# Kernel optimization log

Measured on AMD Instinct MI355X. Metric: run time of the kernel, lower is better.

The kernel has to match this reference:

```python
"""Two consecutive layers of a hybrid post-norm (DeepNorm) decoder trunk.

Each layer has two sub-layers:
  1. Token mixing: a single combined input projection of the normalised residual stream
     whose columns are partitioned into (a) an RWKV-7 time-mixing group (8 heads x 64,
     generalized delta-rule state with data-dependent decay and vector-valued in-context
     learning rate), (b) a DeepSeek-V3-style multi-head latent attention group (8 heads,
     low-rank q and kv latents, decoupled shared rotary key), and (c) two per-channel
     sigmoid gates (one per branch). Each branch is projected to D_MODEL, the branches are
     merged as sigmoid(g_rwkv)*y_rwkv + sigmoid(g_mla)*y_mla, then one output projection.
  2. Channel mixing: gated MLP with a causal depthwise convolution (width 3) between the
     up-projection and the SiLU gate.
Both sub-layers use x <- LayerNorm(alpha*x + f(x)), alpha = (2*DEPTH)**0.25.
16 learned meta tokens are prepended before the first layer and dropped from the output.

Inputs:  x (BATCH, SEQ, D_MODEL) float32, meta tokens (16, D_MODEL), per-layer weights
         stacked along a leading DEPTH axis.
Output:  (BATCH, SEQ, D_MODEL)
"""
import jax, jax.numpy as jnp
from jax import lax
import numpy as np

D_MODEL = 1024
BATCH = 16
SEQ = 4096
DEPTH = 2

N_META = 16

HEAD_DIM = 64
RWKV_HEADS = 8
RWKV_WIDTH = RWKV_HEADS * HEAD_DIM
DECAY_LORA = 64
ICLR_LORA = 64
GATE_LORA = 160
GN_EPS = 64e-5

MLA_HEADS = 8
QK_NOPE_DIM = 64
QK_ROPE_DIM = 32
V_HEAD_DIM = 64
Q_LORA_RANK = 256
KV_LORA_RANK = 256
ROPE_THETA = 10000.0
ATTN_BLOCK = 128
MLA_WIDTH = MLA_HEADS * V_HEAD_DIM

D_FF = 2816
CONV_WIDTH = 3

N_BRANCHES = 2
RWKV_COLS = 3 * RWKV_WIDTH + DECAY_LORA + ICLR_LORA + GATE_LORA
MLA_COLS = Q_LORA_RANK + KV_LORA_RANK + QK_ROPE_DIM
GATE_COLS = N_BRANCHES * D_MODEL
IN_COLS = RWKV_COLS + MLA_COLS + GATE_COLS

DEEPNORM_ALPHA = float((2 * DEPTH) ** 0.25)
DEEPNORM_BETA = float((8 * DEPTH) ** -0.25)
LN_EPS = 1e-5
RMS_EPS = 1e-6


def _layer_norm(x, g, b):
    xf = x.astype(jnp.float32)
    mu = jnp.mean(xf, axis=-1, keepdims=True)
    var = jnp.mean(jnp.square(xf - mu), axis=-1, keepdims=True)
    return ((xf - mu) * lax.rsqrt(var + LN_EPS) * g + b).astype(x.dtype)


def _rms_norm(x, g):
    xf = x.astype(jnp.float32)
    return (xf * lax.rsqrt(jnp.mean(jnp.square(xf), axis=-1, keepdims=True) + RMS_EPS) * g).astype(x.dtype)


def _shift(x, n):
    return jnp.pad(x, ((0, 0), (n, 0), (0, 0)))[:, : x.shape[1]]


def _rope(x, pos):
    half = x.shape[-1] // 2
    inv_freq = ROPE_THETA ** (-jnp.arange(half, dtype=jnp.float32) / half)
    ang = pos.astype(jnp.float32)[:, None] * inv_freq[None, :]
    cos = jnp.cos(ang)[None, :, None, :]
    sin = jnp.sin(ang)[None, :, None, :]
    x1 = x[..., :half].astype(jnp.float32)
    x2 = x[..., half:].astype(jnp.float32)
    return jnp.concatenate([x1 * cos - x2 * sin, x1 * sin + x2 * cos], axis=-1).astype(x.dtype)


def _wkv7_scan(r, decay, k, v, kk, a):
    B, T, H, N = r.shape

    def step(S, inp):
        r_t, w_t, k_t, v_t, kk_t, a_t = inp
        s_kk = jnp.einsum('bhvk,bhk->bhv', S, kk_t)
        S = (S * w_t[:, :, None, :]
             - s_kk[..., :, None] * (kk_t * a_t)[:, :, None, :]
             + v_t[..., :, None] * k_t[:, :, None, :])
        y_t = jnp.einsum('bhvk,bhk->bhv', S, r_t)
        return S, y_t

    xs = tuple(jnp.moveaxis(t, 1, 0) for t in (r, decay, k, v, kk, a))
    S0 = jnp.zeros((B, H, N, N), dtype=r.dtype)
    _, y = lax.scan(step, S0, xs)
    return jnp.moveaxis(y, 0, 1)


def _rwkv7_mix(p, mu, w0, w_lora_up, a0, a_lora_up, g_lora_up, k_k, k_a, r_k, lnx_g, lnx_b):
    B, T, _ = p.shape
    p = p + (_shift(p, 1) - p) * mu
    splits = np.cumsum([RWKV_WIDTH, RWKV_WIDTH, RWKV_WIDTH, DECAY_LORA, ICLR_LORA]).tolist()
    r, k, v, wd, ad, gd = jnp.split(p, splits, axis=-1)
    w_raw = -jax.nn.softplus(-(w0 + jnp.tanh(wd) @ w_lora_up)) - 0.5
    decay = jnp.exp(-jnp.exp(w_raw.astype(jnp.float32))).astype(p.dtype)
    a = jax.nn.sigmoid(a0 + ad @ a_lora_up)
    g = jax.nn.sigmoid(gd) @ g_lora_up

    def heads(t):
        return t.reshape(B, T, RWKV_HEADS, HEAD_DIM)

    kk = heads(k * k_k).astype(jnp.float32)
    kk = (kk / jnp.maximum(jnp.sqrt(jnp.sum(kk * kk, axis=-1, keepdims=True)), 1e-12)).astype(p.dtype)
    k = k * (1.0 + (a - 1.0) * k_a)
    r_h, k_h, v_h, a_h, w_h = heads(r), heads(k), heads(v), heads(a), heads(decay)
    y = _wkv7_scan(r_h, w_h, k_h, v_h, kk, a_h)
    yf = y.astype(jnp.float32)
    ym = jnp.mean(yf, axis=-1, keepdims=True)
    yv = jnp.mean(jnp.square(yf - ym), axis=-1, keepdims=True)
    yn = ((yf - ym) * lax.rsqrt(yv + GN_EPS)).reshape(B, T, RWKV_WIDTH) * lnx_g + lnx_b
    yn = yn.astype(p.dtype)
    bonus = (jnp.sum(r_h * k_h * r_k, axis=-1, keepdims=True) * v_h).reshape(B, T, RWKV_WIDTH)
    return (yn + bonus) * g


def _causal_attention(q, k, v):
    T = q.shape[1]
    scale = 1.0 / float(np.sqrt(q.shape[-1]))
    bounds = [(0, N_META)] + [(s, min(s + ATTN_BLOCK, T)) for s in range(N_META, T, ATTN_BLOCK)]
    outs = []
    for s, e in bounds:
        sc = jnp.einsum('bqhd,bkhd->bhqk', q[:, s:e], k[:, :e],
                        preferred_element_type=jnp.float32) * scale
        causal = jnp.arange(e)[None, :] <= jnp.arange(s, e)[:, None]
        sc = jnp.where(causal[None, None], sc, -jnp.inf)
        probs = jax.nn.softmax(sc, axis=-1).astype(v.dtype)
        outs.append(jnp.einsum('bhqk,bkhd->bqhd', probs, v[:, :e]))
    return jnp.concatenate(outs, axis=1)


def _mla(p, pos, q_norm_g, w_uq, kv_norm_g, w_uk, w_uv):
    B, T, _ = p.shape
    cq, ckv, kr = jnp.split(p, [Q_LORA_RANK, Q_LORA_RANK + KV_LORA_RANK], axis=-1)
    q = (_rms_norm(cq, q_norm_g) @ w_uq).reshape(B, T, MLA_HEADS, QK_NOPE_DIM + QK_ROPE_DIM)
    q = jnp.concatenate([q[..., :QK_NOPE_DIM], _rope(q[..., QK_NOPE_DIM:], pos)], axis=-1)
    ckv = _rms_norm(ckv, kv_norm_g)
    k_nope = (ckv @ w_uk).reshape(B, T, MLA_HEADS, QK_NOPE_DIM)
    v = (ckv @ w_uv).reshape(B, T, MLA_HEADS, V_HEAD_DIM)
    k_rope = _rope(kr[:, :, None, :], pos)
    k = jnp.concatenate([k_nope, jnp.broadcast_to(k_rope, (B, T, MLA_HEADS, QK_ROPE_DIM))], axis=-1)
    return _causal_attention(q, k, v).reshape(B, T, MLA_WIDTH)


def _conv_ffn(x, w_up, conv_w, conv_b, w_down):
    u = x @ w_up
    u = sum(conv_w[CONV_WIDTH - 1 - j] * _shift(u, j) for j in range(CONV_WIDTH)) + conv_b
    gate, val = jnp.split(u, 2, axis=-1)
    return (jax.nn.silu(gate) * val) @ w_down


def setup_inputs(seed: int = 0) -> dict:
    key = jax.random.key(seed)
    ks = iter(list(jax.random.split(key, 48)))
    L = DEPTH
    beta = DEEPNORM_BETA

    def nrm(shape, scale):
        return scale * jax.random.normal(next(ks), shape, jnp.float32)

    def gain(shape):
        return 1.0 + nrm(shape, 0.02)

    def unif(shape, lo, hi):
        return jax.random.uniform(next(ks), shape, jnp.float32, lo, hi)

    return {
        'x': nrm((BATCH, SEQ, D_MODEL), 1.0),
        'meta_tokens': nrm((N_META, D_MODEL), 1.0),
        'ln_in_g': gain((D_MODEL,)),
        'ln_in_b': nrm((D_MODEL,), 0.02),
        'w_in': nrm((L, D_MODEL, IN_COLS), D_MODEL ** -0.5),
        'mu_shift': unif((L, RWKV_COLS), 0.0, 1.0),
        'w0': unif((L, RWKV_WIDTH), -5.0, 1.0),
        'w_lora_up': nrm((L, DECAY_LORA, RWKV_WIDTH), 0.1),
        'a0': nrm((L, RWKV_WIDTH), 0.5),
        'a_lora_up': nrm((L, ICLR_LORA, RWKV_WIDTH), 0.1),
        'g_lora_up': nrm((L, GATE_LORA, RWKV_WIDTH), GATE_LORA ** -0.5),
        'k_k': 0.85 + nrm((L, RWKV_WIDTH), 0.02),
        'k_a': gain((L, RWKV_WIDTH)),
        'r_k': nrm((L, RWKV_HEADS, HEAD_DIM), 0.1),
        'lnx_g': gain((L, RWKV_WIDTH)),
        'lnx_b': nrm((L, RWKV_WIDTH), 0.02),
        'q_norm_g': gain((L, Q_LORA_RANK)),
        'w_uq': nrm((L, Q_LORA_RANK, MLA_HEADS * (QK_NOPE_DIM + QK_ROPE_DIM)), Q_LORA_RANK ** -0.5),
        'kv_norm_g': gain((L, KV_LORA_RANK)),
        'w_uk': nrm((L, KV_LORA_RANK, MLA_HEADS * QK_NOPE_DIM), KV_LORA_RANK ** -0.5),
        'w_uv': nrm((L, KV_LORA_RANK, MLA_HEADS * V_HEAD_DIM), KV_LORA_RANK ** -0.5),
        'w_proj_rwkv': nrm((L, RWKV_WIDTH, D_MODEL), beta * RWKV_WIDTH ** -0.5),
        'w_proj_mla': nrm((L, MLA_WIDTH, D_MODEL), beta * MLA_WIDTH ** -0.5),
        'w_out': nrm((L, D_MODEL, D_MODEL), beta * D_MODEL ** -0.5),
        'ln1_g': gain((L, D_MODEL)),
        'ln1_b': nrm((L, D_MODEL), 0.02),
        'w_up': nrm((L, D_MODEL, 2 * D_FF), D_MODEL ** -0.5),
        'conv_w': nrm((L, CONV_WIDTH, 2 * D_FF), CONV_WIDTH ** -0.5),
        'conv_b': nrm((L, 2 * D_FF), 0.02),
        'w_down': nrm((L, D_FF, D_MODEL), beta * D_FF ** -0.5),
        'ln2_g': gain((L, D_MODEL)),
        'ln2_b': nrm((L, D_MODEL), 0.02),
    }


def reference(x, meta_tokens, ln_in_g, ln_in_b, w_in, mu_shift, w0, w_lora_up, a0, a_lora_up,
              g_lora_up, k_k, k_a, r_k, lnx_g, lnx_b, q_norm_g, w_uq, kv_norm_g, w_uk, w_uv,
              w_proj_rwkv, w_proj_mla, w_out, ln1_g, ln1_b, w_up, conv_w, conv_b, w_down,
              ln2_g, ln2_b):
    B = x.shape[0]
    meta = jnp.broadcast_to(meta_tokens[None].astype(x.dtype), (B, N_META, D_MODEL))
    h = jnp.concatenate([meta, x], axis=1)
    T = h.shape[1]
    pos = jnp.arange(T, dtype=jnp.int32)
    h = _layer_norm(h, ln_in_g, ln_in_b)
    for l in range(DEPTH):
        p = h @ w_in[l]
        p_rwkv, p_mla, p_gate = jnp.split(p, [RWKV_COLS, RWKV_COLS + MLA_COLS], axis=-1)
        y_rwkv = _rwkv7_mix(p_rwkv, mu_shift[l], w0[l], w_lora_up[l], a0[l], a_lora_up[l],
                            g_lora_up[l], k_k[l], k_a[l], r_k[l], lnx_g[l], lnx_b[l])
        y_mla = _mla(p_mla, pos, q_norm_g[l], w_uq[l], kv_norm_g[l], w_uk[l], w_uv[l])
        gate_rwkv, gate_mla = jnp.split(jax.nn.sigmoid(p_gate), N_BRANCHES, axis=-1)
        mixed = gate_rwkv * (y_rwkv @ w_proj_rwkv[l]) + gate_mla * (y_mla @ w_proj_mla[l])
        h = _layer_norm(DEEPNORM_ALPHA * h + mixed @ w_out[l], ln1_g[l], ln1_b[l])
        f = _conv_ffn(h, w_up[l], conv_w[l], conv_b[l], w_down[l])
        h = _layer_norm(DEEPNORM_ALPHA * h + f, ln2_g[l], ln2_b[l])
    return h[:, N_META:]
```

## Files before the change

### kernel.hip

```cpp
#include <hip/hip_runtime.h>
#include <hip/hip_cooperative_groups.h>
#include <cstdio>
#include <cstring>
namespace cg = cooperative_groups;

#ifndef PHMASK
#define PHMASK 0xFFFF
#endif
#ifndef PROBE_HOT
#define PROBE_HOT 0
#endif
#ifndef PROBE_FI
#define PROBE_FI 0
#endif
#ifndef REPMASK
#define REPMASK 0
#endif
typedef unsigned short u16;
using bf16x8 = __attribute__((ext_vector_type(8))) short;
using f32x4 = __attribute__((ext_vector_type(4))) float;

constexpr int B_ = 16, SEQ_ = 4096, NMETA_ = 16, T_ = 4112, M_ = B_ * T_, D_ = 1024;
constexpr int PC_ = 2368;
constexpr int PMLA_ = 1824, PKV_ = 2080, PKR_ = 2336;
constexpr int DFF_ = 2816;
constexpr float ALPHA_ = 1.4142135623730951f;

constexpr size_t OFF_H = 0;
constexpr size_t OFF_P = OFF_H + (size_t)M_ * 1024 * 4;
constexpr size_t OFF_DEC = OFF_P + (size_t)M_ * PC_ * 2;
constexpr size_t OFF_AA = OFF_DEC + (size_t)M_ * 512 * 4;
constexpr size_t OFF_GG = OFF_AA + (size_t)M_ * 512 * 2;
constexpr size_t OFF_Q = OFF_GG + (size_t)M_ * 512 * 2;
constexpr size_t OFF_W = OFF_Q + (size_t)M_ * 768 * 2;
constexpr size_t W_IN = 0;
constexpr size_t W_G = W_IN + (size_t)2432 * 1024;
constexpr size_t W_LW = W_G + (size_t)2048 * 1024;
constexpr size_t W_LA = W_LW + (size_t)512 * 64;
constexpr size_t W_LG = W_LA + (size_t)512 * 64;
constexpr size_t W_UQ = W_LG + (size_t)512 * 192;
constexpr size_t W_UK = W_UQ + (size_t)768 * 256;
constexpr size_t W_UV = W_UK + (size_t)512 * 256;
constexpr size_t W_PR = W_UV + (size_t)512 * 256;
constexpr size_t W_PM = W_PR + (size_t)1024 * 512;
constexpr size_t W_OUT = W_PM + (size_t)1024 * 512;
constexpr size_t W_UP = W_OUT + (size_t)1024 * 1024;
constexpr size_t W_DN = W_UP + (size_t)5632 * 1024;
constexpr size_t W_LAYER = W_DN + (size_t)1024 * 2816;
constexpr size_t OFF_ROPE = OFF_W + 2 * W_LAYER * 2;
constexpr size_t OFF_CTR = OFF_ROPE + (size_t)T_ * 16 * 8;
constexpr size_t OFF_ZERO = OFF_CTR + 256;
constexpr size_t OFF_BAR = OFF_ZERO + 8192;
constexpr size_t OFF_HB2 = OFF_BAR + 16384;
constexpr size_t WS_TOTAL = OFF_HB2 + (size_t)512 * 1024 * 2;
constexpr int HB_SPLIT = 65280;

struct Job { const float* src; u16* dst; int ld, c0, K, Kpad, Nv, Np, mode, tile0; };
struct Params {
  const float* in[32];
  float* out;
  char* ws;
  Job jobs[26];
  int nconv;
  int pad0;
};

__constant__ double ROPE_C[16] = {0.15915494309189535, 0.08949940160889101, 0.050329212104487035, 0.0283021958306234,
                                  0.015915494309189534, 0.008949940160889102, 0.005032921210448704, 0.00283021958306234,
                                  0.0015915494309189536, 0.0008949940160889102, 0.0005032921210448703, 0.00028302195830623395,
                                  0.00015915494309189535, 8.949940160889102e-05, 5.0329212104487035e-05, 2.8302195830623396e-05};

__device__ __forceinline__ int launder(int x) { asm volatile("" : "+v"(x)); return x; }
typedef __bf16 bf16x2_t __attribute__((ext_vector_type(2)));
typedef float f32x2_t __attribute__((ext_vector_type(2)));
__device__ __forceinline__ unsigned pk2(float a, float b) {
  f32x2_t v = {a, b};
  bf16x2_t r = __builtin_convertvector(v, bf16x2_t);
  return *(unsigned*)&r;
}
__device__ __forceinline__ u16 f2bf(float f) { return (u16)(pk2(f, 0.f) & 0xffffu); }
__device__ __forceinline__ float bf2f(unsigned h) { return __uint_as_float(h << 16); }
__device__ __forceinline__ float bflo(unsigned w) { return __uint_as_float(w << 16); }
__device__ __forceinline__ float bfhi(unsigned w) { return __uint_as_float(w & 0xffff0000u); }
__device__ __forceinline__ float sigmoidf_(float x) { return 1.0f / (1.0f + __expf(-x)); }

__device__ __forceinline__ int fresh_lane() { int x; asm volatile("v_mbcnt_lo_u32_b32 %0, -1, 0\n\tv_mbcnt_hi_u32_b32 %0, -1, %0" : "=v"(x)); return x; }
#define PHASE_TID const int tid = wave0 * 64 + fresh_lane(); const int lane = tid & 63, wave = tid >> 6; (void)lane; (void)wave;
template <int CTRL>
__device__ __forceinline__ float dppf(float x) {
  return __int_as_float(__builtin_amdgcn_update_dpp(0, __float_as_int(x), CTRL, 0xF, 0xF, true));
}
__device__ __forceinline__ float sum8(float x) {
  x += dppf<0xB1>(x);
  x += dppf<0x4E>(x);
  x += dppf<0x141>(x);
  return x;
}
__device__ __forceinline__ float sum16(float x) {
  x = sum8(x);
  x += dppf<0x140>(x);
  return x;
}
__device__ __forceinline__ float shx(float x, int lane, int o) {
  return __int_as_float(__builtin_amdgcn_ds_bpermute((lane ^ o) << 2, __float_as_int(x)));
}
__device__ __forceinline__ float wave_sum(float x, int lane) {
  x = sum16(x);
  x += shx(x, lane, 16);
  x += shx(x, lane, 32);
  return x;
}

constexpr int BM = 128, BN = 128, BK = 64, LDT = 64;
constexpr int SMEM_BYTES = 73728;

template <int MODE>
struct AL {
  const void* base;
  int ld;
  int row0;
  int t0;
  int kvalid;
  const float* mu;
  int fn;
  struct Raw { uint4 x, y; };
  __device__ __forceinline__ Raw fetch(int r, int k) const {
    Raw w;
    { unsigned z = (MODE == 3) ? (unsigned)launder(0) : 0u; w.x = make_uint4(z, z, z, z); w.y = w.x; }
    if (MODE == 0) {
      const float* p = (const float*)base + (size_t)(row0 + r) * ld + k;
      w.x = *(const uint4*)p;
      w.y = *(const uint4*)(p + 4);
    } else if (MODE == 1) {
      const u16* p = (const u16*)base + (size_t)(row0 + r) * ld + k;
      w.x = *(const uint4*)p;
    } else if (MODE == 4) {
      const float* p = (const float*)base + (size_t)(row0 + r) * ld + k;
      float4 a = *(const float4*)p, b = *(const float4*)(p + 4);
      w.x = make_uint4(pk2(a.x, a.y), pk2(a.z, a.w), pk2(b.x, b.y), pk2(b.z, b.w));
    } else if (MODE == 2) {
      int t = t0 + r;
      if (t >= 0 && t < T_) {
        const float* p = (const float*)base + (size_t)(row0 + t) * ld + k;
        w.x = *(const uint4*)p;
        w.y = *(const uint4*)(p + 4);
      }
    } else {
      int row = row0 + r;
      int t = row % T_;
      if (k < kvalid) {
        const u16* p = (const u16*)base + (size_t)row * ld + k;
        w.x = *(const uint4*)p;
        if (t > 0) w.y = *(const uint4*)(p - ld);
      }
    }
    return w;
  }
  __device__ __forceinline__ uint4 cvt(const Raw& w, int k) const {
    if (MODE == 0 || MODE == 2) {
      uint4 o;
      o.x = pk2(__uint_as_float(w.x.x), __uint_as_float(w.x.y));
      o.y = pk2(__uint_as_float(w.x.z), __uint_as_float(w.x.w));
      o.z = pk2(__uint_as_float(w.y.x), __uint_as_float(w.y.y));
      o.w = pk2(__uint_as_float(w.y.z), __uint_as_float(w.y.w));
      return o;
    } else if (MODE == 1 || MODE == 4) {
      return w.x;
    } else {
      if (k >= kvalid) { unsigned z = (unsigned)launder(0); return make_uint4(z, z, z, z); }
      unsigned cw[4] = {w.x.x, w.x.y, w.x.z, w.x.w};
      unsigned pw[4] = {w.y.x, w.y.y, w.y.z, w.y.w};
      unsigned ow[4];
#pragma unroll
      for (int e = 0; e < 4; e++) {
        float x0 = bflo(cw[e]), x1 = bfhi(cw[e]);
        float p0 = bflo(pw[e]), p1 = bfhi(pw[e]);
        float v0 = x0 + (p0 - x0) * mu[k + 2 * e];
        float v1 = x1 + (p1 - x1) * mu[k + 2 * e + 1];
        if (fn == 0) {
          v0 = 1.0f - 2.0f / (__expf(2.0f * v0) + 1.0f);
          v1 = 1.0f - 2.0f / (__expf(2.0f * v1) + 1.0f);
        } else if (fn == 2) {
          v0 = sigmoidf_(v0);
          v1 = sigmoidf_(v1);
        }
        ow[e] = pk2(v0, v1);
      }
      return make_uint4(ow[0], ow[1], ow[2], ow[3]);
    }
  }
};

template <int NI>
__device__ __forceinline__ void zero_acc(f32x4 (&acc)[4][NI]) {
#pragma unroll
  for (int i = 0; i < 4; i++)
#pragma unroll
    for (int j = 0; j < NI; j++) acc[i][j] = f32x4{0.f, 0.f, 0.f, 0.f};
}

#define REP4(X) X(0) X(1) X(2) X(3)
template <class ALT, int NI>
__device__ __forceinline__ void gemm_loop(f32x4 (&acc)[4][NI], const ALT& al, const u16* __restrict__ Bt, int ldb, int n0,
                                          int K, char* smem, const int tid) {
  const int lane = tid & 63, wave = tid >> 6;
  const int wr = wave >> 1, wc = wave & 1, fr = lane & 15, fq = lane >> 4;
  const int lr = tid >> 3, lk = (tid & 7) * 8, lsw = ((tid & 7) ^ (lr & 7)) * 8;
// ... 833 lines not shown
        float a[4], c[4];
        unpack4(cq, a);
        unpack4(ckv, c);
        float s1 = a[0] * a[0] + a[1] * a[1] + a[2] * a[2] + a[3] * a[3];
        float s2 = c[0] * c[0] + c[1] * c[1] + c[2] * c[2] + c[3] * c[3];
        s1 = wave_sum(s1, lane);
        s2 = wave_sum(s2, lane);
        float r1 = rsqrtf(s1 * (1.0f / 256.0f) + 1e-6f), r2 = rsqrtf(s2 * (1.0f / 256.0f) + 1e-6f);
        float4 g1 = *(const float4*)(qg + lane * 4), g2 = *(const float4*)(kvg + lane * 4);
        *(uint2*)(pr + PMLA_ + lane * 4) = make_uint2(pk2(a[0] * r1 * g1.x, a[1] * r1 * g1.y), pk2(a[2] * r1 * g1.z, a[3] * r1 * g1.w));
        *(uint2*)(pr + PKV_ + lane * 4) = make_uint2(pk2(c[0] * r2 * g2.x, c[1] * r2 * g2.y), pk2(c[2] * r2 * g2.z, c[3] * r2 * g2.w));
        if (lane < 16) {
          int t = row % T_;
          float x1 = bf2f(pr[PKR_ + lane]), x2 = bf2f(pr[PKR_ + 16 + lane]);
          float2 cs = ROPE[t * 16 + lane];
          pr[PKR_ + lane] = f2bf(x1 * cs.x - x2 * cs.y);
          pr[PKR_ + 16 + lane] = f2bf(x1 * cs.y + x2 * cs.x);
        }
      }
      const float* mu = p.in[5] + (size_t)l * 1824;
      for (int tile = blockIdx.x; tile < 514 * 12; tile += nblk) {
        int mt = tile / 12, sub = tile % 12, which = sub >> 2, nt = sub & 3;
        f32x4 acc[4][4];
        zero_acc(acc);
        ACC_COORDS
        if (which == 0) {
          AL<3> al{P + 1536, PC_, mt * 128, 0, 64, mu + 1536, 0};
          gemm_loop(acc, al, WL + W_LW, 64, nt * 128, 64, smem, tid);
          const float* w0 = p.in[6] + l * 512;
#pragma unroll
          for (int mi = 0; mi < 4; mi++)
#pragma unroll
            for (int ni = 0; ni < 4; ni++) {
              int col = nt * 128 + wc * 64 + ni * 16 + fr;
              float w0c = w0[col];
#pragma unroll
              for (int j = 0; j < 4; j++) {
                int row = mt * 128 + wr * 64 + mi * 16 + fq * 4 + j;
                float x = -(acc[mi][ni][j] + w0c);
                float sp = fmaxf(x, 0.f) + log1pf(__expf(-fabsf(x)));
                float wraw = -sp - 0.5f;
                DEC[(size_t)row * 512 + col] = __expf(-__expf(wraw));
              }
            }
        } else if (which == 1) {
          AL<3> al{P + 1600, PC_, mt * 128, 0, 64, mu + 1600, 1};
          gemm_loop(acc, al, WL + W_LA, 64, nt * 128, 64, smem, tid);
          const float* a0 = p.in[8] + l * 512;
#pragma unroll
          for (int mi = 0; mi < 4; mi++)
#pragma unroll
            for (int ni = 0; ni < 4; ni++) {
              int col = nt * 128 + wc * 64 + ni * 16 + fr;
              float a0c = a0[col];
#pragma unroll
              for (int j = 0; j < 4; j++) {
                int row = mt * 128 + wr * 64 + mi * 16 + fq * 4 + j;
                AA[(size_t)row * 512 + col] = f2bf(sigmoidf_(acc[mi][ni][j] + a0c));
              }
            }
        } else {
          AL<3> al{P + 1664, PC_, mt * 128, 0, 160, mu + 1664, 2};
          gemm_loop(acc, al, WL + W_LG, 192, nt * 128, 192, smem, tid);
#pragma unroll
          for (int mi = 0; mi < 4; mi++)
#pragma unroll
            for (int ni = 0; ni < 4; ni++) {
              int col = nt * 128 + wc * 64 + ni * 16 + fr;
#pragma unroll
              for (int j = 0; j < 4; j++) {
                int row = mt * 128 + wr * 64 + mi * 16 + fq * 4 + j;
                GG[(size_t)row * 512 + col] = f2bf(acc[mi][ni][j]);
              }
            }
        }
      }
    }
    }
    if (kph == 2) {
    PHASE_TID
    for (int it_ = 0; it_ * nblk < 257 * 14; it_++) {
      int mt, sub;
      if (!map_tile(it_, nblk, 257, 14, mt, sub)) continue;
      f32x4 acc[8][4];
      zero_acc8(acc);
      ACC_COORDS
      if (sub < 6) {
        ADma al{P + PMLA_, PC_, mt * 256, 0, ZERO, 0};
        gemm3(acc, al, WL + W_UQ, 256, sub * 128, 256, smem, tid);
#pragma unroll
        for (int mi = 0; mi < 8; mi++)
#pragma unroll
          for (int ni = 0; ni < 4; ni++) {
            int col = sub * 128 + wc * 64 + ni * 16 + fq * 4;
            int row = mt * 256 + wr * 128 + mi * 16 + fr;
            *(uint2*)(Q + (size_t)row * 768 + col) = make_uint2(pk2(acc[mi][ni][0], acc[mi][ni][1]), pk2(acc[mi][ni][2], acc[mi][ni][3]));
          }
      } else if (sub < 10) {
        int nt = sub - 6;
        ADma al{P + PKV_, PC_, mt * 256, 0, ZERO, 0};
        gemm3(acc, al, WL + W_UK, 256, nt * 128, 256, smem, tid);
#pragma unroll
        for (int mi = 0; mi < 8; mi++)
#pragma unroll
          for (int ni = 0; ni < 4; ni++) {
            int col = nt * 128 + wc * 64 + ni * 16 + fq * 4;
            int row = mt * 256 + wr * 128 + mi * 16 + fr;
            *(uint2*)(KN + (size_t)row * 512 + col) = make_uint2(pk2(acc[mi][ni][0], acc[mi][ni][1]), pk2(acc[mi][ni][2], acc[mi][ni][3]));
          }
      } else {
        int nt = sub - 10;
        ADma al{P + PKV_, PC_, mt * 256, 0, ZERO, 0};
        gemm3<4, false>(acc, al, WL + W_UV, 256, nt * 128, 256, smem, tid);
#pragma unroll
        for (int mi = 0; mi < 8; mi++)
#pragma unroll
          for (int ni = 0; ni < 4; ni++) {
            int col = nt * 128 + wc * 64 + ni * 16 + fr;
            int row = mt * 256 + wr * 128 + mi * 16 + fq * 4;
            int b = row / T_, t = row % T_;
            size_t o = ((size_t)(b * 512 + col)) * T_ + t;
            *(uint2*)(VT + o) = make_uint2(pk2(acc[mi][ni][0], acc[mi][ni][1]), pk2(acc[mi][ni][2], acc[mi][ni][3]));
          }
      }
    }
    }
    if (kph == 3) {
    PHASE_TID
    {
      const int xcd = blockIdx.x & 7, loc = blockIdx.x >> 3;
      const int total = 16 * 33;
      const bool scan_wg = (loc < 16), partner = (loc >= (nblk >> 4) && loc < (nblk >> 4) + 16);
      if (scan_wg) {
        scan_unit(p, l, xcd * 16 + loc, smem, launder(tid));
        __syncthreads();
      }
      if (!partner) {
        while (true) {
          if (tid == 0) s_unit = atomicAdd(&CTR[l * 8 + xcd], 1);
          __syncthreads();
          int v = s_unit;
          __syncthreads();
          if (v >= total) break;
          const int tidu = launder(tid);
          int g = v / 66, w = v - g * 66;
          attn_unit(p, xcd * 16 + g * 2 + (w & 1), 32 - (w >> 1), smem, tidu);
          __syncthreads();
        }
      }
    }
    }
    if (kph == 4) {
    PHASE_TID
    for (int it_ = 0; it_ * nblk < 257 * 16; it_++) {
      int mt, nt;
      if (!map_tile(it_, nblk, 257, 16, mt, nt)) continue;
      f32x4 acc[8][2];
      unsigned sg[8][2][2];
      ADma alh = ADma{(mt < 255) ? HB1 : HB2, 1024, (mt < 255) ? mt * 256 : mt * 256 - HB_SPLIT, 0, ZERO, 0};
      zero_acc8(acc);
      const int tid1 = launder(tid);
      gemm3(acc, alh, WL + W_G, 1024, nt * 64, 1024, smem, tid1);
#pragma unroll
      for (int mi = 0; mi < 8; mi++)
#pragma unroll
        for (int ni = 0; ni < 2; ni++) {
          sg[mi][ni][0] = pk2(sigmoidf_(acc[mi][ni][0]), sigmoidf_(acc[mi][ni][1]));
          sg[mi][ni][1] = pk2(sigmoidf_(acc[mi][ni][2]), sigmoidf_(acc[mi][ni][3]));
        }
      zero_acc8(acc);
      {
        ADma aly{YR, 512, mt * 256, 0, ZERO, 0};
        const int tid2 = launder(tid);
      gemm3(acc, aly, WL + W_PR, 512, nt * 64, 512, smem, tid2);
      }
{ const int tidq = launder(tid); const int lane = tidq & 63, wave = tidq >> 6; ACC_COORDS
#pragma unroll
      for (int mi = 0; mi < 8; mi++)
#pragma unroll
        for (int ni = 0; ni < 2; ni++) {
          int col = nt * 64 + wc * 32 + ni * 16 + fq * 4;
          int row = mt * 256 + wr * 128 + mi * 16 + fr;
          *(uint2*)(MIX + (size_t)row * 1024 + col) = make_uint2(pk2(bflo(sg[mi][ni][0]) * acc[mi][ni][0], bfhi(sg[mi][ni][0]) * acc[mi][ni][1]),
                                                                 pk2(bflo(sg[mi][ni][1]) * acc[mi][ni][2], bfhi(sg[mi][ni][1]) * acc[mi][ni][3]));
        }
      }
      zero_acc8(acc);
      const int tid3 = launder(tid);
      gemm3(acc, alh, WL + W_G, 1024, 1024 + nt * 64, 1024, smem, tid3);
#pragma unroll
      for (int mi = 0; mi < 8; mi++)
#pragma unroll
        for (int ni = 0; ni < 2; ni++) {
          sg[mi][ni][0] = pk2(sigmoidf_(acc[mi][ni][0]), sigmoidf_(acc[mi][ni][1]));
          sg[mi][ni][1] = pk2(sigmoidf_(acc[mi][ni][2]), sigmoidf_(acc[mi][ni][3]));
        }
      zero_acc8(acc);
      {
        ADma alm{P + PMLA_, PC_, mt * 256, 0, ZERO, 0};
        const int tid4 = launder(tid);
      gemm3(acc, alm, WL + W_PM, 512, nt * 64, 512, smem, tid4);
      }
{ const int tidq = launder(tid); const int lane = tidq & 63, wave = tidq >> 6; ACC_COORDS
#pragma unroll
      for (int mi = 0; mi < 8; mi++)
#pragma unroll
        for (int ni = 0; ni < 2; ni++) {
          int col = nt * 64 + wc * 32 + ni * 16 + fq * 4;
          int row = mt * 256 + wr * 128 + mi * 16 + fr;
          uint2 pm = *(const uint2*)(MIX + (size_t)row * 1024 + col);
          float o0 = bflo(pm.x) + bflo(sg[mi][ni][0]) * acc[mi][ni][0];
          float o1 = bfhi(pm.x) + bfhi(sg[mi][ni][0]) * acc[mi][ni][1];
          float o2 = bflo(pm.y) + bflo(sg[mi][ni][1]) * acc[mi][ni][2];
          float o3 = bfhi(pm.y) + bfhi(sg[mi][ni][1]) * acc[mi][ni][3];
          *(uint2*)(MIX + (size_t)row * 1024 + col) = make_uint2(pk2(o0, o1), pk2(o2, o3));
        }
      }
    }
    }
    if (kph == 5) {
    PHASE_TID
    for (int prb_ = (PROBE_FI ? 0 : 1); prb_ < 2; prb_++)
    for (int it_ = 0; it_ * nblk < 257 * 8; it_++) {
      int mt, nt;
      if (!map_tile(it_, nblk, 257, 8, mt, nt)) continue;
      f32x4 acc[8][4];
      zero_acc8(acc);
      ACC_COORDS
      ADma al{MIX, 1024, mt * 256, 0, ZERO, 0};
      gemm3(acc, al, WL + W_OUT, 1024, nt * 128, 1024, smem, tid);
#pragma unroll
      for (int mi = 0; mi < 8; mi++)
#pragma unroll
        for (int ni = 0; ni < 4; ni++) {
          int col = nt * 128 + wc * 64 + ni * 16 + fq * 4;
          int row = mt * 256 + wr * 128 + mi * 16 + fr;
          float* hp = H + (size_t)row * 1024 + col;
          float* dp = (prb_ == 0) ? (p.out + (size_t)(row & 65535) * 1024 + col) : hp;
          float4 hv = *(const float4*)hp;
          hv.x = ALPHA_ * hv.x + acc[mi][ni][0];
          hv.y = ALPHA_ * hv.y + acc[mi][ni][1];
          hv.z = ALPHA_ * hv.z + acc[mi][ni][2];
          hv.w = ALPHA_ * hv.w + acc[mi][ni][3];
          *(float4*)dp = hv;
        }
    }
    }
    if (kph == 6) {
    PHASE_TID
    for (int row = (blockIdx.x * 4 + wave) * 2; row < M_; row += nblk * 8)
      ln_row2(H + (size_t)row * 1024, H + (size_t)(row + 1) * 1024, p.in[24] + l * 1024, p.in[25] + l * 1024, H + (size_t)row * 1024, H + (size_t)(row + 1) * 1024, lane, HBH + (size_t)row * 1024, HBH + (size_t)(row + 1) * 1024);
    }
    if (kph == 7) {
    PHASE_TID
    {
      const float* cw = p.in[27] + (size_t)l * 3 * 5632;
      const float* cb = p.in[28] + (size_t)l * 5632;
#if PROBE_HOT
      for (int it_ = 0; it_ * nblk < 272 * 44; it_++) {
        int rest, nt;
        if (!map_tile(it_, nblk, 272, 44, rest, nt)) continue;
        f32x4 acc[8][4];
        zero_acc8(acc);
#if PROBE_HOT == 1
        ADma al{HBH, 1024, 0, 0, ZERO, 1, p.ws};
        gemm3(acc, al, WL + W_UP, 1024, 0, 1024, smem, tid);
#else
        int it = rest % 17, b = rest / 17;
        ADma al{HBH, 1024, b * T_, 254 * it - 2, ZERO, 1, p.ws};
        gemm3(acc, al, WL + W_UP, 1024, nt * 128, 1024, smem, tid);
#endif
        float sacc = 0.f;
#pragma unroll
        for (int mi = 0; mi < 8; mi++)
#pragma unroll
          for (int ni = 0; ni < 4; ni++) sacc += acc[mi][ni][0] + acc[mi][ni][1] + acc[mi][ni][2] + acc[mi][ni][3];
        if (sacc == 12345.678f) ACT[tid] = 0;
      }
#endif
      for (int it_ = 0; it_ * nblk < 272 * 44; it_++) {
        int rest, nt;
        if (!map_tile(it_, nblk, 272, 44, rest, nt)) continue;
        int it = rest % 17, b = rest / 17;
        int t0 = 254 * it - 2;
        f32x4 acc[8][4];
        zero_acc8(acc);
        ADma al{HBH, 1024, b * T_, t0, ZERO, 1, p.ws};
        gemm3(acc, al, WL + W_UP, 1024, nt * 128, 1024, smem, launder(tid));
        ACC_COORDS
        float(*ut)[132] = (float(*)[132])smem;
        const int tidh = launder(tid);
        const int c = tidh & 63, rg = tidh >> 6;
        const int gcol = nt * 64 + c, vcol = DFF_ + nt * 64 + c;
        const float g0 = cw[gcol], g1 = cw[5632 + gcol], g2 = cw[2 * 5632 + gcol], gb = cb[gcol];
        const float v0 = cw[vcol], v1 = cw[5632 + vcol], v2 = cw[2 * 5632 + vcol], vb = cb[vcol];
#pragma unroll 1
        for (int half = 0; half < 2; half++) {
          float carry = 0.f;
          if (half == 1) carry = ut[126 + (tid >> 7)][tid & 127];
          __syncthreads();
          if (half == 1) ut[tid >> 7][tid & 127] = carry;
          if (wr == half) {
#pragma unroll
            for (int mi = 0; mi < 8; mi++)
#pragma unroll
              for (int ni = 0; ni < 4; ni++)
                *(float4*)&ut[half * 2 + mi * 16 + fr][wc * 64 + ni * 16 + fq * 4] = make_float4(acc[mi][ni][0], acc[mi][ni][1], acc[mi][ni][2], acc[mi][ni][3]);
          }
          __syncthreads();
          const int nq = half ? 130 : 128;
          int qs = 2 + rg * 32, qe = min(qs + 32, nq);
          float ga = ut[qs - 2][c], gbp = ut[qs - 1][c];
          float va = ut[qs - 2][64 + c], vbp = ut[qs - 1][64 + c];
          for (int q = qs; q < qe; q++) {
            float gc = ut[q][c], vc = ut[q][64 + c];
            int t = t0 + half * 126 + q;
            if (t < T_) {
              float gate = g0 * ga + g1 * gbp + g2 * gc + gb;
              float val = v0 * va + v1 * vbp + v2 * vc + vb;
              float av = gate * sigmoidf_(gate) * val;
              ACT[(size_t)(b * T_ + t) * DFF_ + gcol] = f2bf(av);
            }
            ga = gbp; gbp = gc; va = vbp; vbp = vc;
          }
        }
        __syncthreads();
      }
    }
    }
    if (kph == 8) {
    PHASE_TID
    for (int prb_ = (PROBE_FI ? 0 : 1); prb_ < 2; prb_++)
    for (int it_ = 0; it_ * nblk < 257 * 8; it_++) {
      int mt, nt;
      if (!map_tile(it_, nblk, 257, 8, mt, nt)) continue;
      f32x4 acc[8][4];
      zero_acc8(acc);
      ACC_COORDS
      ADma al{ACT, DFF_, mt * 256, 0, ZERO, 0};
      gemm3(acc, al, WL + W_DN, DFF_, nt * 128, DFF_, smem, tid);
#pragma unroll
      for (int mi = 0; mi < 8; mi++)
#pragma unroll
        for (int ni = 0; ni < 4; ni++) {
          int col = nt * 128 + wc * 64 + ni * 16 + fq * 4;
          int row = mt * 256 + wr * 128 + mi * 16 + fr;
          float* hp = H + (size_t)row * 1024 + col;
          float* dp = (prb_ == 0) ? (p.out + (size_t)(row & 65535) * 1024 + col) : hp;
          float4 hv = *(const float4*)hp;
          hv.x = ALPHA_ * hv.x + acc[mi][ni][0];
          hv.y = ALPHA_ * hv.y + acc[mi][ni][1];
          hv.z = ALPHA_ * hv.z + acc[mi][ni][2];
          hv.w = ALPHA_ * hv.w + acc[mi][ni][3];
          *(float4*)dp = hv;
        }
    }
    }
    if (kph == 9) {
    PHASE_TID
    if (l == 0) {
      for (int row = (blockIdx.x * 4 + wave) * 2; row < M_; row += nblk * 8) {
        u16* hb = (row < HB_SPLIT) ? HB1 + (size_t)row * 1024 : HB2 + (size_t)(row - HB_SPLIT) * 1024;
        ln_row2(H + (size_t)row * 1024, H + (size_t)(row + 1) * 1024, p.in[30], p.in[31], H + (size_t)row * 1024, H + (size_t)(row + 1) * 1024, lane, hb, hb + 1024);
      }
    } else {
      for (int row = (blockIdx.x * 4 + wave) * 2; row < M_; row += nblk * 8) {
        int b = row / T_, t = row % T_;
        if (t >= NMETA_) {
          float* o = p.out + ((size_t)b * SEQ_ + (t - NMETA_)) * 1024;
          ln_row2(H + (size_t)row * 1024, H + (size_t)(row + 1) * 1024, p.in[30] + 1024, p.in[31] + 1024, o, o + 1024, lane, nullptr, nullptr);
        }
      }
    }
    }
    if (ph_ != 19) XB_SYNC();
  }
}

extern "C" void kernel_launch(void* const* d_in, const int* in_sizes, int n_in, void* d_out, int out_size, void* d_ws,
                              size_t ws_size, hipStream_t stream) {
  static int grid_blocks = 0;
  if (!grid_blocks) {
    int dev = 0, cus = 0, per_cu = 0;
    hipGetDevice(&dev);
    hipDeviceGetAttribute(&cus, hipDeviceAttributeMultiprocessorCount, dev);
    hipOccupancyMaxActiveBlocksPerMultiprocessor(&per_cu, mega, 256, 0);
    if (per_cu > 2) per_cu = 2;
    grid_blocks = cus * per_cu;
  }
  if (ws_size < WS_TOTAL) fprintf(stderr, "workspace too small: %zu < %zu\n", ws_size, (size_t)WS_TOTAL);
  Params p;
  memset(&p, 0, sizeof(p));
  for (int i = 0; i < 32; i++) p.in[i] = (const float*)d_in[i];
  p.out = (float*)d_out;
  p.ws = (char*)d_ws;
  u16* wb = (u16*)((char*)d_ws + OFF_W);
  int nj = 0, tiles = 0;
  auto add = [&](const float* src, size_t dst_off, int ld, int c0, int K, int Kpad, int Nv, int Np, int mode) {
    Job& j = p.jobs[nj++];
    j.src = src; j.dst = wb + dst_off; j.ld = ld; j.c0 = c0; j.K = K; j.Kpad = Kpad; j.Nv = Nv; j.Np = Np; j.mode = mode;
    j.tile0 = tiles;
    tiles += (Kpad / 64) * (Np / 64);
  };
  for (int l = 0; l < 2; l++) {
    size_t o = (size_t)l * W_LAYER;
    const float* w_in = (const float*)d_in[4] + (size_t)l * 1024 * 4416;
    add(w_in, o + W_IN, 4416, 0, 1024, 1024, 2368, 2432, 0);
    add(w_in, o + W_G, 4416, 2368, 1024, 1024, 2048, 2048, 0);
    add((const float*)d_in[7] + (size_t)l * 64 * 512, o + W_LW, 512, 0, 64, 64, 512, 512, 0);
    add((const float*)d_in[9] + (size_t)l * 64 * 512, o + W_LA, 512, 0, 64, 64, 512, 512, 0);
    add((const float*)d_in[10] + (size_t)l * 160 * 512, o + W_LG, 512, 0, 160, 192, 512, 512, 0);
    add((const float*)d_in[17] + (size_t)l * 256 * 768, o + W_UQ, 768, 0, 256, 256, 768, 768, 0);
    add((const float*)d_in[19] + (size_t)l * 256 * 512, o + W_UK, 512, 0, 256, 256, 512, 512, 0);
    add((const float*)d_in[20] + (size_t)l * 256 * 512, o + W_UV, 512, 0, 256, 256, 512, 512, 0);
    add((const float*)d_in[21] + (size_t)l * 512 * 1024, o + W_PR, 1024, 0, 512, 512, 1024, 1024, 0);
    add((const float*)d_in[22] + (size_t)l * 512 * 1024, o + W_PM, 1024, 0, 512, 512, 1024, 1024, 0);
    add((const float*)d_in[23] + (size_t)l * 1024 * 1024, o + W_OUT, 1024, 0, 1024, 1024, 1024, 1024, 0);
    add((const float*)d_in[26] + (size_t)l * 1024 * 5632, o + W_UP, 5632, 0, 1024, 1024, 5632, 5632, 1);
    add((const float*)d_in[29] + (size_t)l * 2816 * 1024, o + W_DN, 1024, 0, 2816, 2816, 1024, 1024, 0);
  }
  p.nconv = tiles;
  hipMemsetAsync((char*)d_ws + OFF_BAR, 0, 16384, stream);
  void* args[] = {&p};
  hipError_t e = hipLaunchCooperativeKernel((void*)mega, dim3(grid_blocks), dim3(256), args, 0, stream);
  if (e != hipSuccess) fprintf(stderr, "cooperative launch failed: %s (grid %d)\n", hipGetErrorString(e), grid_blocks);
}
```

Baseline: 11.31 ms.

## Widen gate/proj GEMM tiles to 128 columns and peel the ragged last row-tile

The gate-and-branch-projection phase now runs 256x128 tiles instead of 256x64. It stages the MLA gate sigmoid in a per-block global scratch buffer so the four GEMMs can be chained within one tile. The ragged final row tile (mt=256) of the out-projection and down-projection phases is split off into a separate 64-column pass run by 16 blocks, so the main loops cover an even 256x8 grid. This aims to cut tile count and wave imbalance from the odd 257th row tile. It adds a 64 MB scratch allocation and extra global traffic for the staged gate and intermediate MIX values.

After: 11.06 ms. -2.2%, faster.

```diff
diff --git a/kernel.hip b/kernel.hip
--- a/kernel.hip
+++ b/kernel.hip
@@ -52,7 +52,8 @@
 constexpr size_t OFF_ZERO = OFF_CTR + 256;
 constexpr size_t OFF_BAR = OFF_ZERO + 8192;
 constexpr size_t OFF_HB2 = OFF_BAR + 16384;
-constexpr size_t WS_TOTAL = OFF_HB2 + (size_t)512 * 1024 * 2;
+constexpr size_t OFF_SCR = OFF_HB2 + (size_t)512 * 1024 * 2;
+constexpr size_t WS_TOTAL = OFF_SCR + (size_t)1024 * 65536;
 constexpr int HB_SPLIT = 65280;
 
 struct Job { const float* src; u16* dst; int ld, c0, K, Kpad, Nv, Np, mode, tile0; };
@@ -1192,9 +1193,80 @@
     }
     if (kph == 4) {
     PHASE_TID
-    for (int it_ = 0; it_ * nblk < 257 * 16; it_++) {
+    {
+    u16* scr = (u16*)(p.ws + OFF_SCR) + (size_t)blockIdx.x * 32768;
+    for (int it_ = 0; it_ * nblk < 256 * 8; it_++) {
       int mt, nt;
-      if (!map_tile(it_, nblk, 257, 16, mt, nt)) continue;
+      if (!map_tile(it_, nblk, 256, 8, mt, nt)) continue;
+      f32x4 acc[8][4];
+      ADma alh = ADma{(mt < 255) ? HB1 : HB2, 1024, (mt < 255) ? mt * 256 : mt * 256 - HB_SPLIT, 0, ZERO, 0};
+      zero_acc8(acc);
+      gemm3(acc, alh, WL + W_G, 1024, nt * 128, 1024, smem, launder(tid));
+      { const int tq_ = launder(tid); const int lane = tq_ & 63, wave = tq_ >> 6; ACC_COORDS
+#pragma unroll
+        for (int mi = 0; mi < 8; mi++)
+#pragma unroll
+          for (int ni = 0; ni < 4; ni++) {
+            int col = nt * 128 + wc * 64 + ni * 16 + fq * 4;
+            int row = mt * 256 + wr * 128 + mi * 16 + fr;
+            *(uint2*)(MIX + (size_t)row * 1024 + col) = make_uint2(pk2(sigmoidf_(acc[mi][ni][0]), sigmoidf_(acc[mi][ni][1])),
+                                                                   pk2(sigmoidf_(acc[mi][ni][2]), sigmoidf_(acc[mi][ni][3])));
+          }
+      }
+      zero_acc8(acc);
+      {
+        ADma aly{YR, 512, mt * 256, 0, ZERO, 0};
+        gemm3(acc, aly, WL + W_PR, 512, nt * 128, 512, smem, launder(tid));
+      }
+      { const int tq_ = launder(tid); const int lane = tq_ & 63, wave = tq_ >> 6; ACC_COORDS
+#pragma unroll
+        for (int mi = 0; mi < 8; mi++)
+#pragma unroll
+          for (int ni = 0; ni < 4; ni++) {
+            int col = nt * 128 + wc * 64 + ni * 16 + fq * 4;
+            int row = mt * 256 + wr * 128 + mi * 16 + fr;
+            u16* mp = MIX + (size_t)row * 1024 + col;
+            uint2 s = *(const uint2*)mp;
+            *(uint2*)mp = make_uint2(pk2(bflo(s.x) * acc[mi][ni][0], bfhi(s.x) * acc[mi][ni][1]), pk2(bflo(s.y) * acc[mi][ni][2], bfhi(s.y) * acc[mi][ni][3]));
+          }
+      }
+      zero_acc8(acc);
+      gemm3(acc, alh, WL + W_G, 1024, 1024 + nt * 128, 1024, smem, launder(tid));
+      { const int tq_ = launder(tid); const int lane = tq_ & 63, wave = tq_ >> 6; ACC_COORDS
+#pragma unroll
+        for (int mi = 0; mi < 8; mi++)
+#pragma unroll
+          for (int ni = 0; ni < 4; ni++) {
+            int cl = wc * 64 + ni * 16 + fq * 4, rl = wr * 128 + mi * 16 + fr;
+            *(uint2*)(scr + rl * 128 + cl) = make_uint2(pk2(sigmoidf_(acc[mi][ni][0]), sigmoidf_(acc[mi][ni][1])),
+                                                        pk2(sigmoidf_(acc[mi][ni][2]), sigmoidf_(acc[mi][ni][3])));
+          }
+      }
+      zero_acc8(acc);
+      {
+        ADma alm{P + PMLA_, PC_, mt * 256, 0, ZERO, 0};
+        gemm3(acc, alm, WL + W_PM, 512, nt * 128, 512, smem, launder(tid));
+      }
+      { const int tq_ = launder(tid); const int lane = tq_ & 63, wave = tq_ >> 6; ACC_COORDS
+#pragma unroll
+        for (int mi = 0; mi < 8; mi++)
+#pragma unroll
+          for (int ni = 0; ni < 4; ni++) {
+            int cl = wc * 64 + ni * 16 + fq * 4, rl = wr * 128 + mi * 16 + fr;
+            u16* mp = MIX + (size_t)(mt * 256 + rl) * 1024 + nt * 128 + cl;
+            uint2 t1 = *(const uint2*)mp;
+            uint2 s = *(const uint2*)(scr + rl * 128 + cl);
+            float o0 = bflo(t1.x) + bflo(s.x) * acc[mi][ni][0];
+            float o1 = bfhi(t1.x) + bfhi(s.x) * acc[mi][ni][1];
+            float o2 = bflo(t1.y) + bflo(s.y) * acc[mi][ni][2];
+            float o3 = bfhi(t1.y) + bfhi(s.y) * acc[mi][ni][3];
+            *(uint2*)mp = make_uint2(pk2(o0, o1), pk2(o2, o3));
+          }
+      }
+    }
+    }
+    if (blockIdx.x < 16) {
+      const int mt = 256, nt = blockIdx.x;
       f32x4 acc[8][2];
       unsigned sg[8][2][2];
       ADma alh = ADma{(mt < 255) ? HB1 : HB2, 1024, (mt < 255) ? mt * 256 : mt * 256 - HB_SPLIT, 0, ZERO, 0};
@@ -1261,9 +1333,9 @@
     if (kph == 5) {
     PHASE_TID
     for (int prb_ = (PROBE_FI ? 0 : 1); prb_ < 2; prb_++)
-    for (int it_ = 0; it_ * nblk < 257 * 8; it_++) {
+    for (int it_ = 0; it_ * nblk < 256 * 8; it_++) {
       int mt, nt;
-      if (!map_tile(it_, nblk, 257, 8, mt, nt)) continue;
+      if (!map_tile(it_, nblk, 256, 8, mt, nt)) continue;
       f32x4 acc[8][4];
       zero_acc8(acc);
       ACC_COORDS
@@ -1283,6 +1355,30 @@
           hv.z = ALPHA_ * hv.z + acc[mi][ni][2];
           hv.w = ALPHA_ * hv.w + acc[mi][ni][3];
           *(float4*)dp = hv;
+        }
+    }
+    if (blockIdx.x < 16) {
+      const int mt = 256, n0 = blockIdx.x * 64;
+      f32x4 acc[8][2];
+      zero_acc8(acc);
+      ADma al{MIX, 1024, mt * 256, 0, ZERO, 0};
+      gemm3(acc, al, WL + W_OUT, 1024, n0, 1024, smem, launder(tid));
+      const int tq_ = launder(tid);
+      const int lane = tq_ & 63, wave = tq_ >> 6;
+      ACC_COORDS
+#pragma unroll
+      for (int mi = 0; mi < 8; mi++)
+#pragma unroll
+        for (int ni = 0; ni < 2; ni++) {
+          int col = n0 + wc * 32 + ni * 16 + fq * 4;
+          int row = mt * 256 + wr * 128 + mi * 16 + fr;
+          float* hp = H + (size_t)row * 1024 + col;
+          float4 hv = *(const float4*)hp;
+          hv.x = ALPHA_ * hv.x + acc[mi][ni][0];
+          hv.y = ALPHA_ * hv.y + acc[mi][ni][1];
+          hv.z = ALPHA_ * hv.z + acc[mi][ni][2];
+          hv.w = ALPHA_ * hv.w + acc[mi][ni][3];
+          *(float4*)hp = hv;
         }
     }
     }
@@ -1371,9 +1467,9 @@
     if (kph == 8) {
     PHASE_TID
     for (int prb_ = (PROBE_FI ? 0 : 1); prb_ < 2; prb_++)
-    for (int it_ = 0; it_ * nblk < 257 * 8; it_++) {
+    for (int it_ = 0; it_ * nblk < 256 * 8; it_++) {
       int mt, nt;
-      if (!map_tile(it_, nblk, 257, 8, mt, nt)) continue;
+      if (!map_tile(it_, nblk, 256, 8, mt, nt)) continue;
       f32x4 acc[8][4];
       zero_acc8(acc);
       ACC_COORDS
@@ -1393,6 +1489,30 @@
           hv.z = ALPHA_ * hv.z + acc[mi][ni][2];
           hv.w = ALPHA_ * hv.w + acc[mi][ni][3];
           *(float4*)dp = hv;
+        }
+    }
+    if (blockIdx.x < 16) {
+      const int mt = 256, n0 = blockIdx.x * 64;
+      f32x4 acc[8][2];
+      zero_acc8(acc);
+      ADma al{ACT, DFF_, mt * 256, 0, ZERO, 0};
+      gemm3(acc, al, WL + W_DN, DFF_, n0, DFF_, smem, launder(tid));
+      const int tq_ = launder(tid);
+      const int lane = tq_ & 63, wave = tq_ >> 6;
+      ACC_COORDS
+#pragma unroll
+      for (int mi = 0; mi < 8; mi++)
+#pragma unroll
+        for (int ni = 0; ni < 2; ni++) {
+          int col = n0 + wc * 32 + ni * 16 + fq * 4;
+          int row = mt * 256 + wr * 128 + mi * 16 + fr;
+          float* hp = H + (size_t)row * 1024 + col;
+          float4 hv = *(const float4*)hp;
+          hv.x = ALPHA_ * hv.x + acc[mi][ni][0];
+          hv.y = ALPHA_ * hv.y + acc[mi][ni][1];
+          hv.z = ALPHA_ * hv.z + acc[mi][ni][2];
+          hv.w = ALPHA_ * hv.w + acc[mi][ni][3];
+          *(float4*)hp = hv;
         }
     }
     }
```
